# Kernel tuning notes

Measured on AMD Instinct MI355X. Metric: run time of the kernel, lower is better.

The kernel has to match this reference:

```python
import jax
import jax.numpy as jnp
from jax import lax

D_MODEL = 1024
BATCH = 2
SEQ = 8192
DEPTH = 4
DEC_BATCH = 32
DEC_SEQ = 1
PAST_LEN = 8192

N_HEADS = 8
HEAD_DIM = 64
D_ATTN = N_HEADS * HEAD_DIM
D_POOL = D_MODEL - D_ATTN
POOL_WINDOWS = (2, 4, 8, 16)
N_POOL_GROUPS = len(POOL_WINDOWS)
POOL_GROUP_DIM = D_POOL // N_POOL_GROUPS
POOL_BUF = max(POOL_WINDOWS) - 1
DILATION_PATTERNS = ((128, 1), (512, 4), (2048, 16))
MAX_WINDOW = max(w for w, _ in DILATION_PATTERNS)
BLOCK = 128
D_IN = 3 * D_ATTN + D_POOL
D_FF = 4 * D_MODEL
D_PLE = 256
EPS = 1e-6
NEG_INF = -1e30
ATTN_SCALE = HEAD_DIM ** -0.5


def rmsnorm(x, g):
    xf = x.astype(jnp.float32)
    y = xf * lax.rsqrt(jnp.mean(xf * xf, axis=-1, keepdims=True) + EPS)
    return (y * g.astype(jnp.float32)).astype(x.dtype)


def _project(xn, w_in):
    B, T, _ = xn.shape
    proj = xn @ w_in
    q = proj[..., :D_ATTN].reshape(B, T, N_HEADS, HEAD_DIM)
    k = proj[..., D_ATTN:2 * D_ATTN].reshape(B, T, N_HEADS, HEAD_DIM)
    v = proj[..., 2 * D_ATTN:3 * D_ATTN].reshape(B, T, N_HEADS, HEAD_DIM)
    u = proj[..., 3 * D_ATTN:]
    return q, k, v, u


def _dilated_attn_prompt(q, k, v, window, dil):
    B, S, H, E = q.shape
    span = window // dil
    lc = -(-S // (dil * BLOCK)) * BLOCK
    nb = lc // BLOCK
    pad = lc * dil - S

    def to_classes(t):
        t = jnp.pad(t, ((0, 0), (0, pad), (0, 0), (0, 0)))
        t = t.reshape(B, lc, dil, H, E).transpose(0, 2, 3, 1, 4)
        return t.reshape(B, dil, H, nb, BLOCK, E)

    def with_prev(t):
        prev = jnp.pad(t, ((0, 0), (0, 0), (0, 0), (1, 0), (0, 0), (0, 0)))[:, :, :, :nb]
        return jnp.concatenate([prev, t], axis=4)

    qb = to_classes(q)
    kb = with_prev(to_classes(k))
    vb = with_prev(to_classes(v))
    s = jnp.einsum('bdhnqe,bdhnke->bdhnqk', qb, kb).astype(jnp.float32) * ATTN_SCALE
    qi = jnp.arange(BLOCK)[:, None]
    kj = jnp.arange(2 * BLOCK)[None, :] - BLOCK
    rel = qi - kj
    key_idx = jnp.arange(nb)[:, None, None] * BLOCK + kj[None]
    mask = (rel >= 0) & (rel <= span) & (key_idx >= 0)
    s = jnp.where(mask, s, NEG_INF)
    m = jnp.max(s, axis=-1, keepdims=True)
    p = jnp.exp(s - m)
    den = jnp.sum(p, axis=-1)
    o = jnp.einsum('bdhnqk,bdhnke->bdhnqe', p, vb.astype(jnp.float32)) / den[..., None]
    lse = m[..., 0] + jnp.log(den)
    o = o.reshape(B, dil, H, lc, E).transpose(0, 3, 1, 2, 4).reshape(B, lc * dil, H, E)[:, :S]
    lse = lse.reshape(B, dil, H, lc).transpose(0, 3, 1, 2).reshape(B, lc * dil, H)[:, :S]
    return o, lse


def _dilated_attn_sample(q, k_ext, v_ext, window, dil):
    T = q.shape[1]
    n_hist = k_ext.shape[1] - T
    span = window // dil
    idx = (n_hist + jnp.arange(T))[:, None] - dil * jnp.arange(span + 1)[None, :]
    valid = idx >= 0
    idx = jnp.maximum(idx, 0)
    kg = k_ext[:, idx]
    vg = v_ext[:, idx]
    s = jnp.einsum('bthe,btkhe->bthk', q, kg).astype(jnp.float32) * ATTN_SCALE
    s = jnp.where(valid[None, :, None, :], s, NEG_INF)
    m = jnp.max(s, axis=-1, keepdims=True)
    p = jnp.exp(s - m)
    den = jnp.sum(p, axis=-1)
    o = jnp.einsum('bthk,btkhe->bthe', p, vg.astype(jnp.float32)) / den[..., None]
    lse = m[..., 0] + jnp.log(den)
    return o, lse


def _pool_mix(u_ext, n_new, pool_w, pool_scale):
    B, R, _ = u_ext.shape
    uf = u_ext.astype(jnp.float32)
    cs = jnp.pad(jnp.cumsum(uf, axis=1), ((0, 0), (1, 0), (0, 0)))
    rows = jnp.arange(R - n_new, R)
    cur = uf[:, R - n_new:]
    groups = []
    for g, w in enumerate(POOL_WINDOWS):
        sl = slice(g * POOL_GROUP_DIM, (g + 1) * POOL_GROUP_DIM)
        lo = jnp.maximum(rows + 1 - w, 0)
        cnt = (rows + 1 - lo).astype(jnp.float32)
        mean = (cs[:, rows + 1, sl] - cs[:, lo, sl]) / cnt[None, :, None]
        groups.append(mean - cur[..., sl])
    z = jnp.stack(groups, axis=2)
    y = jnp.einsum('bngc,gcd->bngd', z, pool_w.astype(jnp.float32))
    y = y.reshape(B, n_new, D_POOL) * pool_scale.astype(jnp.float32)
    return y.astype(u_ext.dtype)


def _mixer_out(outs, lses, pooled, w_out):
    wts = jax.nn.softmax(jnp.stack(lses, axis=0), axis=0)
    attn = jnp.einsum('gbth,gbthe->bthe', wts, jnp.stack(outs, axis=0))
    B, T = attn.shape[:2]
    attn = attn.reshape(B, T, D_ATTN).astype(pooled.dtype)
    return jnp.concatenate([attn, pooled], axis=-1) @ w_out


def _mlp(h, g, w_up, w_down):
    a = jax.nn.relu(rmsnorm(h, g) @ w_up)
    return (a * a) @ w_down


def _ple(h, p, g, w_gate, w_ple):
    gate = jax.nn.sigmoid(rmsnorm(h, g) @ w_gate)
    return (p @ w_ple) * gate


def setup_inputs(seed: int = 0) -> dict:
    key = jax.random.key(seed)
    ks = jax.random.split(key, 20)
    nrm = jax.random.normal
    w_buf = min(MAX_WINDOW, PAST_LEN)
    return {
        'x_prompt': nrm(ks[0], (BATCH, SEQ, D_MODEL), jnp.float32),
        'x_sample': nrm(ks[1], (DEC_BATCH, DEC_SEQ, D_MODEL), jnp.float32),
        'cache_attn_kv': nrm(ks[2], (DEPTH, DEC_BATCH, w_buf, 2, N_HEADS, HEAD_DIM), jnp.float32),
        'state_pool': nrm(ks[3], (DEPTH, DEC_BATCH, POOL_BUF, D_POOL), jnp.float32),
        'p_prompt': nrm(ks[4], (DEPTH, BATCH, SEQ, D_PLE), jnp.float32),
        'p_sample': nrm(ks[5], (DEPTH, DEC_BATCH, DEC_SEQ, D_PLE), jnp.float32),
        'norm_attn_g': 1.0 + 0.05 * nrm(ks[6], (DEPTH, D_MODEL), jnp.float32),
        'w_in': nrm(ks[7], (DEPTH, D_MODEL, D_IN), jnp.float32) * D_MODEL ** -0.5,
        'pool_w': nrm(ks[8], (DEPTH, N_POOL_GROUPS, POOL_GROUP_DIM, POOL_GROUP_DIM), jnp.float32) * POOL_GROUP_DIM ** -0.5,
        'pool_scale': 1.0 + 0.1 * nrm(ks[9], (DEPTH, D_POOL), jnp.float32),
        'w_out': nrm(ks[10], (DEPTH, D_MODEL, D_MODEL), jnp.float32) * D_MODEL ** -0.5,
        'norm_mlp_g': 1.0 + 0.05 * nrm(ks[11], (DEPTH, D_MODEL), jnp.float32),
        'w_up': nrm(ks[12], (DEPTH, D_MODEL, D_FF), jnp.float32) * D_MODEL ** -0.5,
        'w_down': nrm(ks[13], (DEPTH, D_FF, D_MODEL), jnp.float32) * D_FF ** -0.5,
        'ple_norm_g': 1.0 + 0.05 * nrm(ks[14], (DEPTH, D_MODEL), jnp.float32),
        'w_ple_gate': nrm(ks[15], (DEPTH, D_MODEL, D_MODEL), jnp.float32) * D_MODEL ** -0.5,
        'w_ple': nrm(ks[16], (DEPTH, D_PLE, D_MODEL), jnp.float32) * D_PLE ** -0.5,
        'final_norm_g': 1.0 + 0.05 * nrm(ks[17], (D_MODEL,), jnp.float32),
    }


def reference(x_prompt, x_sample, cache_attn_kv, state_pool, p_prompt, p_sample,
              norm_attn_g, w_in, pool_w, pool_scale, w_out, norm_mlp_g, w_up, w_down,
              ple_norm_g, w_ple_gate, w_ple, final_norm_g):
    hp = x_prompt
    hs = x_sample
    S = x_prompt.shape[1]
    T = x_sample.shape[1]
    kv_keep = min(MAX_WINDOW, S)
    kv_p_list, kv_s_list, pool_p_list, pool_s_list = [], [], [], []
    for i in range(DEPTH):
        q, k, v, u = _project(rmsnorm(hp, norm_attn_g[i]), w_in[i])
        outs, lses = [], []
        for window, dil in DILATION_PATTERNS:
            o, l = _dilated_attn_prompt(q, k, v, window, dil)
            outs.append(o)
            lses.append(l)
        pooled = _pool_mix(u, S, pool_w[i], pool_scale[i])
        hp = hp + _mixer_out(outs, lses, pooled, w_out[i])
        hp = hp + _mlp(hp, norm_mlp_g[i], w_up[i], w_down[i])
        hp = hp + _ple(hp, p_prompt[i], ple_norm_g[i], w_ple_gate[i], w_ple[i])
        kv_p_list.append(jnp.stack([k, v], axis=2)[:, S - kv_keep:])
        pool_p_list.append(u[:, S - POOL_BUF:])

        q, k, v, u = _project(rmsnorm(hs, norm_attn_g[i]), w_in[i])
        kv_c = cache_attn_kv[i].astype(k.dtype)
        k_ext = jnp.concatenate([kv_c[:, :, 0], k], axis=1)
        v_ext = jnp.concatenate([kv_c[:, :, 1], v], axis=1)
        outs, lses = [], []
        for window, dil in DILATION_PATTERNS:
            o, l = _dilated_attn_sample(q, k_ext, v_ext, window, dil)
            outs.append(o)
            lses.append(l)
        u_ext = jnp.concatenate([state_pool[i].astype(u.dtype), u], axis=1)
        pooled = _pool_mix(u_ext, T, pool_w[i], pool_scale[i])
        hs = hs + _mixer_out(outs, lses, pooled, w_out[i])
        hs = hs + _mlp(hs, norm_mlp_g[i], w_up[i], w_down[i])
        hs = hs + _ple(hs, p_sample[i], ple_norm_g[i], w_ple_gate[i], w_ple[i])
        kv_s_list.append(jnp.stack([k, v], axis=2))
        pool_s_list.append(u_ext[:, -POOL_BUF:])

    y_prompt = rmsnorm(hp, final_norm_g)
    y_sample = rmsnorm(hs, final_norm_g)
    kv_prompt = jnp.stack(kv_p_list, axis=0)
    kv_sample = jnp.stack(kv_s_list, axis=0)
    pool_prompt = jnp.stack(pool_p_list, axis=0)
    pool_sample = jnp.stack(pool_s_list, axis=0)
    return (y_prompt, y_sample, kv_prompt, kv_sample, pool_prompt, pool_sample)
```

## Files before the change

kernel.hip:

```cpp
#include <hip/hip_runtime.h>
#include <cstdio>
#include <cstdint>
#ifndef MK_SPLIT
#define MK_SPLIT 0
#endif
constexpr int NWAVES = 8;

constexpr int NL = 4, NB = 2, SEQ = 8192, M = NB * SEQ, D = 1024, DIN = 2048, DFF = 4096, DPLE = 256, SB = 32, WBUF = 2048, PBUF = 15, DP = 512;
constexpr float QSCALE = 0.125f * 1.4426950408889634f;
constexpr int N_PHASES = 2 + 6 * NL;
constexpr size_t O_YP = 0, O_YS = (size_t)M * D, O_KVP = O_YS + (size_t)SB * D, O_KVS = O_KVP + (size_t)NL * NB * WBUF * 1024, O_PP = O_KVS + (size_t)NL * SB * 1024,
                 O_PS = O_PP + (size_t)NL * NB * PBUF * DP, O_END = O_PS + (size_t)NL * SB * PBUF * DP;
static_assert(O_END == 34762752, "d_out size");

constexpr size_t MiB = 1u << 20, KiB = 1u << 10;
constexpr size_t WS_CTL = 0, CTL_ZERO_BYTES = 1 * MiB;
constexpr size_t WS_W = 2 * MiB, W_LAYER = 25 * MiB;
constexpr size_t W_IN = 0, W_OUT = 4 * MiB, W_UP = 6 * MiB, W_DN = 14 * MiB, W_GT = 22 * MiB, W_PL = 24 * MiB;
constexpr size_t WS_HB0 = 104 * MiB, WS_HB1 = 136 * MiB;
constexpr size_t WS_H = 168 * MiB;
constexpr size_t WS_QKVU = 232 * MiB;
constexpr size_t WS_AO = 296 * MiB;
constexpr size_t WS_ACT = 328 * MiB;
constexpr size_t WS_PE = 456 * MiB;
constexpr size_t WS_PB = 488 * MiB;
constexpr size_t WS_OPART = 520 * MiB;
constexpr size_t WS_LSE = 568 * MiB;
constexpr size_t WS_SS = 570 * MiB;
constexpr size_t WS_SMP = 572 * MiB;
constexpr size_t WS_END = 576 * MiB;
constexpr size_t SMP_HS = 0, SMP_HSB0 = 128 * KiB, SMP_HSB1 = 192 * KiB, SMP_QS = 256 * KiB, SMP_AOS = 320 * KiB, SMP_ACTS = 384 * KiB, SMP_PSB = 640 * KiB, SMP_SSS = 704 * KiB;
constexpr int CW_TMO = 0, CW_BAR = 4096;

constexpr int RING_OFF = 0, RING_BYTES = 131072;
constexpr int LDSCTL_OFF = RING_BYTES, MISC_OFF = LDSCTL_OFF + 320;
constexpr int LDS_BYTES = 147456;
static_assert(MISC_OFF + 128 <= LDS_BYTES, "LDS map");

#define GAS __attribute__((address_space(1)))
#define LAS __attribute__((address_space(3)))
typedef unsigned short bf16;
typedef unsigned v4u __attribute__((ext_vector_type(4)));
typedef unsigned v2u __attribute__((ext_vector_type(2)));
typedef float f32x4 __attribute__((ext_vector_type(4)));
typedef float f32x16 __attribute__((ext_vector_type(16)));
typedef short bf16x8 __attribute__((ext_vector_type(8)));
typedef short s16x4 __attribute__((ext_vector_type(4)));
typedef GAS unsigned gu32;
#define LDS_WAIT() asm volatile("s_waitcnt lgkmcnt(0)" ::: "memory")
#define VM_WAIT() asm volatile("s_waitcnt vmcnt(0)" ::: "memory")
__device__ __forceinline__ unsigned f2bf(float f) { unsigned u = __builtin_bit_cast(unsigned, f); return (u + 0x7fffu + ((u >> 16) & 1u)) >> 16; }
__device__ __forceinline__ unsigned pk2(float lo, float hi) { return f2bf(lo) | (f2bf(hi) << 16); }
__device__ __forceinline__ float bflo(unsigned w) { return __uint_as_float(w << 16); }
__device__ __forceinline__ float bfhi(unsigned w) { return __uint_as_float(w & 0xffff0000u); }
__device__ __forceinline__ float wave_sum(float v) {
// ... 55 lines not shown
    __device__ __forceinline__ void operator()(const f32x4 (&acc)[2][2][4][2], const Unit& u, int wr, int wc, int fr, int fq) const {
        asm volatile("" : "+v"(fr), "+v"(fq));
        bf16_t* O = (bf16_t*)(KWS() + WS_PE);
        const int row0 = u.pm * BM + wr * 64 + fr, col0 = u.pn * BM + wc * 32 + 8 * fq;
#pragma unroll
        for (int ai = 0; ai < 2; ++ai)
#pragma unroll
            for (int m = 0; m < 4; ++m) { bf16_t* rowp = O + (size_t)(row0 + ai * HALF + m * 16) * ldc + col0;
#pragma unroll
                for (int bj = 0; bj < 2; ++bj) *(u32x4*)(rowp + bj * HALF) = pack8(acc[ai][bj][m][0], acc[ai][bj][m][1]); }
    }
};
struct EpiProj {
    static constexpr bool PERM = true, AFTER_DRAIN = false;
    int l;
    __device__ __forceinline__ void operator()(const f32x4 (&acc)[2][2][4][2], const Unit& u, int wr, int wc, int fr, int fq) const {
        asm volatile("" : "+v"(fr), "+v"(fq));
        unsigned char* ws = KWS(); float* outp = KOUT();
        bf16_t* O = (bf16_t*)(ws + WS_QKVU); const float* ss = (const float*)(ws + WS_SS);
        float* kv_out = outp + O_KVP + (size_t)l * NB * WBUF * 1024; float* pool_out = outp + O_PP + (size_t)l * NB * PBUF * DP;
        const int row0 = u.pm * BM + wr * 64 + fr, col0 = u.pn * BM + wc * 32 + 8 * fq;
        const float sc = (u.pn < 2) ? QSCALE : 1.0f;
        const int b = u.pm >> 5, t0 = (u.pm & 31) * BM + wr * 64 + fr;
        const bool kvt = (u.pn >= 2) && (u.pn < 6) && ((u.pm & 31) >= 24);
        const bool plt = (u.pn >= 6) && ((u.pm & 31) == 31);
#pragma unroll
        for (int ai = 0; ai < 2; ++ai)
#pragma unroll
            for (int m = 0; m < 4; ++m) { const int row = row0 + ai * HALF + m * 16, t = t0 + ai * HALF + m * 16;
                const float rs = row_rstd(ss, row);
#pragma unroll
                for (int bj = 0; bj < 2; ++bj) { const int col = col0 + bj * HALF;
                    const f32x4 v0 = acc[ai][bj][m][0] * rs, v1 = acc[ai][bj][m][1] * rs;
                    *(u32x4*)(O + (size_t)row * 2048 + col) = pack8(v0 * sc, v1 * sc);
                    if (kvt) { float* p = kv_out + ((size_t)(b * 2048 + (t - 6144)) * 1024 + (col - 512)); *(f32x4*)p = v0; *(f32x4*)(p + 4) = v1; }
                    if (plt && t >= 8177) { float* p = pool_out + ((size_t)(b * 15 + (t - 8177)) * 512 + (col - 1536)); *(f32x4*)p = v0; *(f32x4*)(p + 4) = v1; } } }
    }
};
struct EpiUp {
    static constexpr bool PERM = true, AFTER_DRAIN = false;
    int l;
    __device__ __forceinline__ void operator()(const f32x4 (&acc)[2][2][4][2], const Unit& u, int wr, int wc, int fr, int fq) const {
        asm volatile("" : "+v"(fr), "+v"(fq));
        unsigned char* ws = KWS();
        bf16_t* O = (bf16_t*)(ws + WS_ACT); const float* ss = (const float*)(ws + WS_SS) + (size_t)M * 4;
        const int row0 = u.pm * BM + wr * 64 + fr, col0 = u.pn * BM + wc * 32 + 8 * fq;
#pragma unroll
        for (int ai = 0; ai < 2; ++ai)
#pragma unroll
            for (int m = 0; m < 4; ++m) { const int row = row0 + ai * HALF + m * 16;
                const float rs = row_rstd(ss, row);
#pragma unroll
                for (int bj = 0; bj < 2; ++bj) {
                    f32x4 v0 = acc[ai][bj][m][0] * rs, v1 = acc[ai][bj][m][1] * rs;
#pragma unroll
                    for (int e = 0; e < 4; ++e) { const float a = fmaxf(v0[e], 0.f), c = fmaxf(v1[e], 0.f); v0[e] = a * a; v1[e] = c * c; }
                    const u32x4 pk = pack8(v0, v1);
#ifdef REP_EPI4
                    for (int rep = 0; rep < REP_EPI4; ++rep) { asm volatile("" ::: "memory"); *(u32x4*)(O + (size_t)row * 4096 + col0 + bj * HALF) = pk; }
#else
                    *(u32x4*)(O + (size_t)row * 4096 + col0 + bj * HALF) = pk;
#endif
                    } }
    }
};
__device__ __forceinline__ void ss_finish(PG8_LAS unsigned char* lds, float* ssout, const Unit& u) {
    asm volatile("s_waitcnt lgkmcnt(0)" ::: "memory"); __builtin_amdgcn_s_barrier(); asm volatile("" ::: "memory");
// ... 309 lines not shown
    for (int r = 0; r < 2; ++r) {
#pragma unroll
        for (int j = 0; j < 4; ++j) s[r] += (v[r][j][0] * v[r][j][0] + v[r][j][1] * v[r][j][1]) + (v[r][j][2] * v[r][j][2] + v[r][j][3] * v[r][j][3]);
        s[r] = wave_sum(s[r]);
        v2u* o8 = (v2u*)(orow + r * dr * D) + lane;
#pragma unroll
        for (int j = 0; j < 4; ++j) { v2u o; o.x = pk2(v[r][j][0], v[r][j][1]); o.y = pk2(v[r][j][2], v[r][j][3]); o8[64 * j] = o; }
        if (lane < 4) ssrow[r * dr * 4 + lane] = (lane == 0) ? s[r] : 0.f;
    }
}
__device__ __forceinline__ void cvt_item4(const float* __restrict__ src, bf16* __restrict__ dst, int item, int lane) {
    const size_t idx = (size_t)item * 2048 + lane * 8;
    f32x4 a[4], b[4];
#pragma unroll
    for (int j = 0; j < 4; ++j) { a[j] = *(const f32x4*)(src + idx + 512 * j); b[j] = *(const f32x4*)(src + idx + 512 * j + 4); }
#pragma unroll
    for (int j = 0; j < 4; ++j) { v4u o; o.x = pk2(a[j][0], a[j][1]); o.y = pk2(a[j][2], a[j][3]); o.z = pk2(b[j][0], b[j][1]); o.w = pk2(b[j][2], b[j][3]); *(v4u*)(dst + idx + 512 * j) = o; }
}
__device__ __forceinline__ void final_row(const float* __restrict__ hrow, float rstd, const float* __restrict__ gf, float* __restrict__ yrow, int lane) {
#pragma unroll
    for (int j = 0; j < 4; ++j) { const f32x4 v = ((const f32x4*)hrow + lane)[64 * j], gg = ((const f32x4*)gf + lane)[64 * j]; ((f32x4*)yrow + lane)[64 * j] = v * rstd * gg; }
}

__device__ __forceinline__ void final_row_bf(const bf16* __restrict__ hrow, float rstd, const float* __restrict__ gf, float* __restrict__ yrow, int lane) {
#pragma unroll
    for (int j = 0; j < 2; ++j) { const v4u x = ((const v4u*)hrow + lane)[64 * j]; const f32x4 g0 = ((const f32x4*)gf)[(64 * j + lane) * 2], g1 = ((const f32x4*)gf)[(64 * j + lane) * 2 + 1];
        f32x4 a = {bflo(x.x), bfhi(x.x), bflo(x.y), bfhi(x.y)}, b = {bflo(x.z), bfhi(x.z), bflo(x.w), bfhi(x.w)};
        ((f32x4*)yrow)[(64 * j + lane) * 2] = a * rstd * g0; ((f32x4*)yrow)[(64 * j + lane) * 2 + 1] = b * rstd * g1; }
}

__device__ __forceinline__ int crow(int i, int hi) { return (i & 3) + 8 * (i >> 2) + 4 * hi; }
__device__ __forceinline__ s16x4 vtr(LAS unsigned char* p) { typedef short v4i16_t __attribute__((ext_vector_type(4))); return __builtin_bit_cast(s16x4, __builtin_amdgcn_ds_read_tr16_b64_v4i16((LAS v4i16_t*)p)); }
__device__ __forceinline__ unsigned cvtpk(float lo, float hi) { typedef float f2 __attribute__((ext_vector_type(2))); typedef __bf16 b2 __attribute__((ext_vector_type(2))); f2 v = {lo, hi}; b2 b = __builtin_convertvector(v, b2); return __builtin_bit_cast(unsigned, b); }
__device__ __forceinline__ void attn_tile(const bf16* __restrict__ X  , int h, int dsh, int r, int c0, LAS unsigned char* vst  ,
                                          bf16* __restrict__ OP  , float* __restrict__ LS  , int lane) {
    const int r32 = lane & 31, hi = lane >> 5;
    const int nskip = (c0 < 128) ? ((128 - c0) >> 5) : 0;
    const float NEG = -1e30f;
    bf16x8 qf[4];
    { const bf16* qp = X + (size_t)(((c0 + r32) << dsh) + r) * 2048 + h * 64 + 8 * hi;
#pragma unroll
      for (int ds = 0; ds < 4; ++ds) qf[ds] = *(const bf16x8*)(qp + 16 * ds); }
    f32x16 s[5];
#pragma unroll
    for (int blk = 0; blk < 5; ++blk) {
        if (blk >= nskip) {
            const int kc = c0 - 128 + 32 * blk + r32;
            const bf16* kp = X + (size_t)((kc << dsh) + r) * 2048 + 512 + h * 64 + 8 * hi;
            f32x16 a;
#pragma unroll
            for (int i = 0; i < 16; ++i) a[i] = 0.f;
#pragma unroll
            for (int ds = 0; ds < 4; ++ds) a = __builtin_amdgcn_mfma_f32_32x32x16_bf16(*(const bf16x8*)(kp + 16 * ds), qf[ds], a, 0, 0, 0);
            s[blk] = a;
        } else {
#pragma unroll
            for (int i = 0; i < 16; ++i) s[blk][i] = NEG;
        }
    }
#pragma unroll
    for (int i = 0; i < 16; ++i) { const int kr = crow(i, hi); if (kr < r32) s[0][i] = NEG; if (kr > r32) s[4][i] = NEG; }
    float m = s[4][0];
#pragma unroll
    for (int blk = 0; blk < 5; ++blk)
#pragma unroll
        for (int i = 0; i < 16; ++i) m = fmaxf(m, s[blk][i]);
    m = fmaxf(m, __shfl_xor(m, 32));
    float l = 0.f;
#pragma unroll
    for (int blk = 0; blk < 5; ++blk)
#pragma unroll
        for (int i = 0; i < 16; ++i) { const float p = __builtin_amdgcn_exp2f(s[blk][i] - m); s[blk][i] = p; l += p; }
    l += __shfl_xor(l, 32);
    f32x16 o[2];
#pragma unroll
    for (int i = 0; i < 16; ++i) { o[0][i] = 0.f; o[1][i] = 0.f; }
    const int vrow8 = (lane >> 2) & 7, vc = (lane & 3) + 4 * (lane >> 5);
    const int vb = (4 * hi + ((lane & 15) >> 2)) * 64 + ((lane >> 4) & 1) * 32 + (lane & 3) * 8;
#pragma unroll
    for (int blk = 0; blk < 5; ++blk) {
        if (blk >= nskip) {
            LAS unsigned char* buf = vst + (blk & 1) * 4096;
            const int kb = c0 - 128 + 32 * blk;
            v4u vv[4];
#pragma unroll
            for (int i = 0; i < 4; ++i) { const int kc = kb + 8 * i + vrow8; vv[i] = *(const v4u*)(X + (size_t)((kc << dsh) + r) * 2048 + 1024 + h * 64 + 8 * vc); }
#pragma unroll
            for (int i = 0; i < 4; ++i) *(LAS v4u*)(buf + i * 1024 + lane * 16) = vv[i];
            LDS_WAIT(); asm volatile("" ::: "memory");
#pragma unroll
            for (int s2 = 0; s2 < 2; ++s2) {
                v4u pw; pw.x = cvtpk(s[blk][8 * s2 + 0], s[blk][8 * s2 + 1]); pw.y = cvtpk(s[blk][8 * s2 + 2], s[blk][8 * s2 + 3]); pw.z = cvtpk(s[blk][8 * s2 + 4], s[blk][8 * s2 + 5]); pw.w = cvtpk(s[blk][8 * s2 + 6], s[blk][8 * s2 + 7]);
                const bf16x8 pf = __builtin_bit_cast(bf16x8, pw);
#pragma unroll
                for (int d0 = 0; d0 < 2; ++d0) {
                    const s16x4 a = vtr(buf + vb + (2 * s2) * 1024 + d0 * 512), b = vtr(buf + vb + (2 * s2 + 1) * 1024 + d0 * 512);
                    const bf16x8 vf = (bf16x8){a[0], a[1], a[2], a[3], b[0], b[1], b[2], b[3]};
                    o[d0] = __builtin_amdgcn_mfma_f32_32x32x16_bf16(vf, pf, o[d0], 0, 0, 0);
                }
            }
            LDS_WAIT(); asm volatile("" ::: "memory");
        }
    }
    const float inv = 1.0f / l;
    const int tq = ((c0 + r32) << dsh) + r;
    bf16* op = OP + (size_t)tq * 512 + h * 64 + 4 * hi;
#pragma unroll
    for (int d0 = 0; d0 < 2; ++d0)
#pragma unroll
        for (int gq = 0; gq < 4; ++gq) { v2u w; w.x = cvtpk(o[d0][4 * gq] * inv, o[d0][4 * gq + 1] * inv); w.y = cvtpk(o[d0][4 * gq + 2] * inv, o[d0][4 * gq + 3] * inv); *(v2u*)(op + 32 * d0 + 8 * gq) = w; }
    if (hi == 0) LS[(size_t)tq * 8 + h] = m + __builtin_amdgcn_logf(l);
}
__device__ __forceinline__ void merge_z_unit(const bf16* __restrict__ QKVU, const bf16* __restrict__ OPART, const float* __restrict__ LSE, bf16* __restrict__ AO, int b, int h, int T0, int tid) {
    const int ch = tid & 7, tg = tid >> 3;
    const int w = 2 << (h >> 1);
    const size_t rowb = (size_t)b * SEQ;
    const bf16* ub = QKVU + rowb * 2048 + 1536 + h * 64 + 8 * ch;
    float sacc[8];
#pragma unroll
    for (int e = 0; e < 8; ++e) sacc[e] = 0.f;
    const int tfirst = T0 + 8 * tg;
    for (int j = 1; j < w; ++j) { const int tt = tfirst - j; if (tt >= 0) { const v4u x = *(const v4u*)(ub + (size_t)tt * 2048);
        sacc[0] += bflo(x.x); sacc[1] += bfhi(x.x); sacc[2] += bflo(x.y); sacc[3] += bfhi(x.y); sacc[4] += bflo(x.z); sacc[5] += bfhi(x.z); sacc[6] += bflo(x.w); sacc[7] += bfhi(x.w); } }
#pragma unroll 1
    for (int i = 0; i < 8; ++i) {
        const int t = tfirst + i; const size_t row = rowb + t;
        const float l0 = LSE[((size_t)0 * M + row) * 8 + h], l1 = LSE[((size_t)1 * M + row) * 8 + h], l2 = LSE[((size_t)2 * M + row) * 8 + h];
        const float mx = fmaxf(l0, fmaxf(l1, l2));
        float w0 = __builtin_amdgcn_exp2f(l0 - mx), w1 = __builtin_amdgcn_exp2f(l1 - mx), w2 = __builtin_amdgcn_exp2f(l2 - mx);
        const float inv = 1.0f / (w0 + w1 + w2); w0 *= inv; w1 *= inv; w2 *= inv;
        const v4u a0 = *(const v4u*)(OPART + ((size_t)0 * M + row) * 512 + h * 64 + 8 * ch), a1 = *(const v4u*)(OPART + ((size_t)1 * M + row) * 512 + h * 64 + 8 * ch), a2 = *(const v4u*)(OPART + ((size_t)2 * M + row) * 512 + h * 64 + 8 * ch);
        v4u oa;
        oa.x = pk2(w0 * bflo(a0.x) + w1 * bflo(a1.x) + w2 * bflo(a2.x), w0 * bfhi(a0.x) + w1 * bfhi(a1.x) + w2 * bfhi(a2.x));
        oa.y = pk2(w0 * bflo(a0.y) + w1 * bflo(a1.y) + w2 * bflo(a2.y), w0 * bfhi(a0.y) + w1 * bfhi(a1.y) + w2 * bfhi(a2.y));
        oa.z = pk2(w0 * bflo(a0.z) + w1 * bflo(a1.z) + w2 * bflo(a2.z), w0 * bfhi(a0.z) + w1 * bfhi(a1.z) + w2 * bfhi(a2.z));
        oa.w = pk2(w0 * bflo(a0.w) + w1 * bflo(a1.w) + w2 * bflo(a2.w), w0 * bfhi(a0.w) + w1 * bfhi(a1.w) + w2 * bfhi(a2.w));
        *(v4u*)(AO + row * 1024 + h * 64 + 8 * ch) = oa;
        const v4u x = *(const v4u*)(ub + (size_t)t * 2048);
        float u8[8] = {bflo(x.x), bfhi(x.x), bflo(x.y), bfhi(x.y), bflo(x.z), bfhi(x.z), bflo(x.w), bfhi(x.w)};
#pragma unroll
        for (int e = 0; e < 8; ++e) sacc[e] += u8[e];
        const float rc = 1.0f / (float)((t + 1 < w) ? (t + 1) : w);
        v4u oz; oz.x = pk2(sacc[0] * rc - u8[0], sacc[1] * rc - u8[1]); oz.y = pk2(sacc[2] * rc - u8[2], sacc[3] * rc - u8[3]); oz.z = pk2(sacc[4] * rc - u8[4], sacc[5] * rc - u8[5]); oz.w = pk2(sacc[6] * rc - u8[6], sacc[7] * rc - u8[7]);
        *(v4u*)(AO + row * 1024 + 512 + h * 64 + 8 * ch) = oz;
        const int td = t + 1 - w;
        if (td >= 0) { const v4u y = *(const v4u*)(ub + (size_t)td * 2048);
            sacc[0] -= bflo(y.x); sacc[1] -= bfhi(y.x); sacc[2] -= bflo(y.y); sacc[3] -= bfhi(y.y); sacc[4] -= bflo(y.z); sacc[5] -= bfhi(y.z); sacc[6] -= bflo(y.w); sacc[7] -= bfhi(y.w); }
    }
}

__device__ __forceinline__ void sample_attn_unit(const float* __restrict__ ckv  , const float* __restrict__ spool  ,
                                                 const float* __restrict__ QS, const float* __restrict__ kvnew  , float* __restrict__ psout  ,
                                                 bf16* __restrict__ AOS, int bs, int h, LAS float* red, int wave, int lane, int tid) {
    const int ks = lane >> 4, d4 = lane & 15;
    const f32x4 q4 = *(const f32x4*)(QS + bs * 512 + h * 64 + 4 * d4);
    const float* cb = ckv + (size_t)bs * 2048 * 1024 + h * 64 + 4 * d4;
    const float* nk = kvnew + bs * 1024 + h * 64 + 4 * d4;
    float sc[13]; f32x4 vv[13];
#pragma unroll
    for (int i = 0; i < 13; ++i) {
        const int idx = wave * 52 + i * 4 + ks; const bool valid = idx < 387;
        const int g = (idx >= 258) ? 2 : ((idx >= 129) ? 1 : 0), j = idx - g * 129;
        const float* kp = (valid && j > 0) ? (cb + (size_t)(2048 - (j << (2 * g))) * 1024) : nk;
        const f32x4 k4 = *(const f32x4*)kp; vv[i] = *(const f32x4*)(kp + 512);
        float d = (q4[0] * k4[0] + q4[1] * k4[1]) + (q4[2] * k4[2] + q4[3] * k4[3]);
        d += __shfl_xor(d, 1); d += __shfl_xor(d, 2); d += __shfl_xor(d, 4); d += __shfl_xor(d, 8);
        sc[i] = valid ? d : -1e30f;
    }
    float m = sc[0];
#pragma unroll
    for (int i = 1; i < 13; ++i) m = fmaxf(m, sc[i]);
    m = fmaxf(m, __shfl_xor(m, 16)); m = fmaxf(m, __shfl_xor(m, 32));
    float l = 0.f; f32x4 o = {0.f, 0.f, 0.f, 0.f};
#pragma unroll
    for (int i = 0; i < 13; ++i) { const float p = __builtin_amdgcn_exp2f(sc[i] - m); l += p; o += vv[i] * p; }
    l += __shfl_xor(l, 16); l += __shfl_xor(l, 32);
#pragma unroll
    for (int e = 0; e < 4; ++e) { o[e] += __shfl_xor(o[e], 16); o[e] += __shfl_xor(o[e], 32); }
    if (ks == 0) *(LAS f32x4*)(red + wave * 68 + 4 * d4) = o;
    if (lane == 0) { red[wave * 68 + 64] = m; red[wave * 68 + 65] = l; }
    __syncthreads();
// ... 38 lines not shown
#pragma unroll
    for (int a = 0; a < 2; ++a)
#pragma unroll
        for (int c = 0; c < 4; ++c)
#pragma unroll
            for (int i = 0; i < 4; ++i) red[(wave * 32 + 16 * a + 4 * kq + i) * 64 + 16 * c + r16] = acc[a][c][i];
    __syncthreads();
    const int row = tid >> 4, c4 = (tid & 15) * 4;
    f32x4 sum = (f32x4){0.f, 0.f, 0.f, 0.f};
#pragma unroll
    for (int w = 0; w < 8; ++w) sum += *(const LAS f32x4*)(red + (w * 32 + row) * 64 + c4);
    return sum;
}
__device__ __forceinline__ float srstd(const float* __restrict__ sss, int row) {
    const f32x4* p = (const f32x4*)(sss + row * 16); const f32x4 a = p[0] + p[1] + p[2] + p[3];
    return __builtin_amdgcn_rsqf(((a[0] + a[1]) + (a[2] + a[3])) * (1.0f / 1024.0f) + 1e-6f);
}
__device__ __forceinline__ void sss_put(float* __restrict__ sss, int row, int task, const f32x4 o, int tid) {
    float q = (o[0] * o[0] + o[1] * o[1]) + (o[2] * o[2] + o[3] * o[3]);
    q += __shfl_xor(q, 1); q += __shfl_xor(q, 2); q += __shfl_xor(q, 4); q += __shfl_xor(q, 8);
    if ((tid & 15) == 0) sss[row * 16 + task] = q;
}

struct Args { const float* in[18]; float* out; unsigned char* ws; int ph_lo, ph_hi; };
#define IN(k) (lo <= (k) && (k) < hi)
#ifndef REP_P0
#define REP_P0 1
#endif
#ifndef REP_P1
#define REP_P1 1
#endif
#ifndef REP_P2
#define REP_P2 1
#endif
#ifndef REP_P2S
#define REP_P2S 1
#endif
#ifndef REP_P4
#define REP_P4 1
#endif
#ifndef REP_P3
#define REP_P3 1
#endif
#ifndef REP_P5
#define REP_P5 1
#endif
#ifndef REP_P6
#define REP_P6 1
#endif
#ifndef REP_PE
#define REP_PE 1
#endif
#ifndef REP_S1
#define REP_S1 1
#endif
#ifndef REP_S4
#define REP_S4 1
#endif
#define SEAM(k) do { if (IN((k) + 1)) { bar.bar = (unsigned*)(KWS() + WS_CTL) + CW_BAR; xcd_barrier(bar); } } while (0)
#define PH_TID() int lane = (int)__builtin_amdgcn_mbcnt_hi(~0u, __builtin_amdgcn_mbcnt_lo(~0u, 0u)); asm volatile("" : "+v"(lane)); const int tid = wave * 64 + lane;
template <int L> __device__ __forceinline__ void layer_phases(LAS unsigned char* lds, const int lo, const int hi, const int G, const int bx, const int wave, XcdBarrier& bar) {
    constexpr int l = L;
    LAS float* red0 = (LAS float*)(lds + RING_OFF); LAS float* red1 = (LAS float*)(lds + RING_OFF + 65536);
        const int pb = 1 + 6 * l;
        if (IN(pb + 0)) {
            PH_TID();
            for (int rep = 0; rep < REP_S1; ++rep)
            if (bx < DIN / 64) {
                unsigned char* ws = KWS(); float* outp = KOUT();
                const bf16* hsbx = (const bf16*)(ws + WS_SMP + ((l & 1) ? SMP_HSB1 : SMP_HSB0));
                for (int t = bx; t < DIN / 64; t += G) {
                    const f32x4 v = sg_tile<D>(hsbx, (const bf16*)(ws + WS_W + l * W_LAYER + W_IN), t * 64, red0, wave, lane, tid) * srstd((const float*)(ws + WS_SMP + SMP_SSS), tid >> 4);
                    const int row = tid >> 4, col = t * 64 + (tid & 15) * 4;
                    if (col < 512) *(f32x4*)((float*)(ws + WS_SMP + SMP_QS) + row * 512 + col) = v * QSCALE;
                    else if (col < 1536) *(f32x4*)(outp + O_KVS + (size_t)l * SB * 1024 + row * 1024 + (col - 512)) = v;
                    else *(f32x4*)(outp + O_PS + (size_t)l * SB * PBUF * DP + (size_t)(row * 15 + 14) * 512 + (col - 1536)) = v;
                    __syncthreads();
                }
            }
            unsigned char* ws = KWS();
            pg8::Gemm g{(const bf16*)(ws + ((l & 1) ? WS_HB1 : WS_HB0)), (const bf16*)(ws + WS_W + l * W_LAYER + W_IN), M, DIN, D}; pg8::StaticOrder S; S.init(M, DIN, G, bx);
            pg8::EpiProj E{l};
            for (int rep = 0; rep < REP_P1; ++rep)
            pg8::gemm_phase<pg8::EpiProj, pg8::StaticOrder, true, true>(lds + RING_OFF, g, S, E, wave);
            SEAM(pb + 0);
        }
        if (IN(pb + 1)) {
            PH_TID();
            { unsigned char* ws = KWS(); float* outp = KOUT();
              const float* cache_kv = KIN(2) + (size_t)l * SB * 2048 * 1024; const float* state_pool = KIN(3) + (size_t)l * SB * PBUF * DP;
              for (int rep = 0; rep < REP_P2S; ++rep)
              for (int su = bx; su < SB * 8; su += G)
                sample_attn_unit(cache_kv, state_pool, (const float*)(ws + WS_SMP + SMP_QS), outp + O_KVS + (size_t)l * SB * 1024, outp + O_PS + (size_t)l * SB * PBUF * DP, (bf16*)(ws + WS_SMP + SMP_AOS), su >> 3, su & 7, red0, wave, lane, tid); }
            { unsigned char* ws = KWS();
              const bf16* QKVU = (const bf16*)(ws + WS_QKVU); bf16* OPART = (bf16*)(ws + WS_OPART); float* LSE = (float*)(ws + WS_LSE);
              for (int rep = 0; rep < REP_P2; ++rep)
              for (int uid = bx; uid < 256; uid += G) {
                const int h = uid & 7, bc = uid >> 3, b = bc >> 4, T0 = (bc & 15) * 512;
                const bf16* X = QKVU + (size_t)b * SEQ * 2048;
                LAS unsigned char* vst = lds + RING_OFF + 8192 + wave * 8192;
                for (int tile = wave; tile < 48; tile += 8) {
                    const int gp = tile >> 4, idx = tile & 15;
                    int dsh, r, c0;
                    if (gp == 0) { dsh = 0; r = 0; c0 = T0 + 32 * idx; }
                    else if (gp == 1) { dsh = 2; r = idx & 3; c0 = (T0 >> 2) + 32 * (idx >> 2); }
                    else { dsh = 4; r = idx; c0 = T0 >> 4; }
                    attn_tile(X, h, dsh, r, c0, vst, OPART + ((size_t)gp * M + (size_t)b * SEQ) * 512, LSE + ((size_t)gp * M + (size_t)b * SEQ) * 8, lane);
                }
                VM_WAIT(); __syncthreads();
                merge_z_unit(QKVU, OPART, LSE, (bf16*)(ws + WS_AO), b, h, T0, tid);
              } }
            SEAM(pb + 1);
        }
        if (IN(pb + 2)) {
            PH_TID();
            if (bx < D / 64) {
                unsigned char* ws = KWS();
                float* HS = (float*)(ws + WS_SMP + SMP_HS); bf16* hsbx = (bf16*)(ws + WS_SMP + ((l & 1) ? SMP_HSB1 : SMP_HSB0));
                for (int t = bx; t < D / 64; t += G) {
                    const f32x4 s = sg_tile<D>((const bf16*)(ws + WS_SMP + SMP_AOS), (const bf16*)(ws + WS_W + l * W_LAYER + W_OUT), t * 64, red0, wave, lane, tid);
                    const int row = tid >> 4, col = t * 64 + (tid & 15) * 4;
                    const f32x4 o = *(const f32x4*)(HS + row * D + col) + s;
                    *(f32x4*)(HS + row * D + col) = o; v2u w; w.x = pk2(o[0], o[1]); w.y = pk2(o[2], o[3]); *(v2u*)(hsbx + row * D + col) = w;
                    sss_put((float*)(ws + WS_SMP + SMP_SSS) + 512, row, t, o, tid);
                    __syncthreads();
                }
            }
            unsigned char* ws = KWS();
            pg8::Gemm g{(const bf16*)(ws + WS_AO), (const bf16*)(ws + WS_W + l * W_LAYER + W_OUT), M, D, D}; pg8::StaticOrder S; S.init(M, D, G, bx);
            for (int rep = 0; rep < REP_P3; ++rep) {
            pg8::EpiRes E{l, 0, rep < REP_P3 - 1};
            pg8::gemm_phase<pg8::EpiRes, pg8::StaticOrder, false, true>(lds + RING_OFF, g, S, E, wave); }
            SEAM(pb + 2);
        }
        if (IN(pb + 3)) {
            PH_TID();
            for (int rep = 0; rep < REP_S4; ++rep)
            if (bx < DFF / 64) {
                unsigned char* ws = KWS();
                bf16* ACTS = (bf16*)(ws + WS_SMP + SMP_ACTS);
                for (int t = bx; t < DFF / 64; t += G) {
                    const f32x4 s = sg_tile<D>((const bf16*)(ws + WS_SMP + ((l & 1) ? SMP_HSB1 : SMP_HSB0)), (const bf16*)(ws + WS_W + l * W_LAYER + W_UP), t * 64, red0, wave, lane, tid) * srstd((const float*)(ws + WS_SMP + SMP_SSS) + 512, tid >> 4);
                    const int row = tid >> 4, col = t * 64 + (tid & 15) * 4;
// ... 153 lines not shown
```

Baseline: 2.348 ms.

## Stage attention K/V through async global-to-LDS DMA with double buffering

The dilated attention tile now loads Q, K and V blocks with global_load_lds_dwordx4 into swizzled, double-buffered LDS slots, issuing the next blocks' DMA while MFMAs run on the current one. Output is written through LDS so global stores are coalesced. The merge/pooling unit is restructured to batch its loads up front and use a templated sliding window per pooling width. The WS_AO workspace moves to 200 MiB, and repeat macros are added for profiling. The aim is to hide global-load latency in the attention phase, at the cost of more LDS per wave and hand-written waitcnt bookkeeping that must match the DMA issue order.

```diff
diff --git a/kernel.hip b/kernel.hip
--- a/kernel.hip
+++ b/kernel.hip
@@ -20,7 +20,8 @@
 constexpr size_t WS_HB0 = 104 * MiB, WS_HB1 = 136 * MiB;
 constexpr size_t WS_H = 168 * MiB;
 constexpr size_t WS_QKVU = 232 * MiB;
-constexpr size_t WS_AO = 296 * MiB;
+constexpr int QP = 2048;
+constexpr size_t WS_AO = 200 * MiB;
 constexpr size_t WS_ACT = 328 * MiB;
 constexpr size_t WS_PE = 456 * MiB;
 constexpr size_t WS_PB = 488 * MiB;
@@ -142,7 +143,7 @@
 #pragma unroll
                 for (int bj = 0; bj < 2; ++bj) { const int col = col0 + bj * HALF;
                     const f32x4 v0 = acc[ai][bj][m][0] * rs, v1 = acc[ai][bj][m][1] * rs;
-                    *(u32x4*)(O + (size_t)row * 2048 + col) = pack8(v0 * sc, v1 * sc);
+                    *(u32x4*)(O + (size_t)row * QP + col) = pack8(v0 * sc, v1 * sc);
                     if (kvt) { float* p = kv_out + ((size_t)(b * 2048 + (t - 6144)) * 1024 + (col - 512)); *(f32x4*)p = v0; *(f32x4*)(p + 4) = v1; }
                     if (plt && t >= 8177) { float* p = pool_out + ((size_t)(b * 15 + (t - 8177)) * 512 + (col - 1536)); *(f32x4*)p = v0; *(f32x4*)(p + 4) = v1; } } }
     }
@@ -518,31 +519,54 @@
 __device__ __forceinline__ int crow(int i, int hi) { return (i & 3) + 8 * (i >> 2) + 4 * hi; }
 __device__ __forceinline__ s16x4 vtr(LAS unsigned char* p) { typedef short v4i16_t __attribute__((ext_vector_type(4))); return __builtin_bit_cast(s16x4, __builtin_amdgcn_ds_read_tr16_b64_v4i16((LAS v4i16_t*)p)); }
 __device__ __forceinline__ unsigned cvtpk(float lo, float hi) { typedef float f2 __attribute__((ext_vector_type(2))); typedef __bf16 b2 __attribute__((ext_vector_type(2))); f2 v = {lo, hi}; b2 b = __builtin_convertvector(v, b2); return __builtin_bit_cast(unsigned, b); }
-__device__ __forceinline__ void attn_tile(const bf16* __restrict__ X  , int h, int dsh, int r, int c0, LAS unsigned char* vst  ,
+__device__ __forceinline__ void glds16(const void* gsrc, unsigned lds_dst) { unsigned keep;
+    asm volatile("s_mov_b32 %0, m0\n\ts_mov_b32 m0, %2\n\ts_nop 0\n\tglobal_load_lds_dwordx4 %1, off\n\ts_mov_b32 m0, %0" : "=&s"(keep) : "v"(gsrc), "s"(lds_dst) : "memory"); }
+#define VMW(n) asm volatile("s_waitcnt vmcnt(" #n ")" ::: "memory")
+__device__ __forceinline__ void attn_tile(const bf16* __restrict__ X  , int h, int dsh, int r, int c0, LAS unsigned char* wst  ,
                                           bf16* __restrict__ OP  , float* __restrict__ LS  , int lane) {
+    asm volatile("" : "+v"(lane));
     const int r32 = lane & 31, hi = lane >> 5;
     const int nskip = (c0 < 128) ? ((128 - c0) >> 5) : 0;
     const float NEG = -1e30f;
+    LAS unsigned char* kst = wst; LAS unsigned char* vst = wst + 8192;
+    const unsigned kst_a = (unsigned)__builtin_amdgcn_readfirstlane((int)(size_t)kst), vst_a = kst_a + 8192u;
+    const int krow8 = lane >> 3, vrow8 = (lane >> 2) & 7;
+    const bf16* kcol = X + (size_t)r * QP + h * 64;
+    const bf16* vcol = X + (size_t)r * QP + 1024 + h * 64 + 8 * ((lane & 3) + 4 * (lane >> 5));
+#define DMA_K(blk, slot) do { _Pragma("unroll") for (int i_ = 0; i_ < 4; ++i_) { const int row_ = 8 * i_ + krow8; int kc_ = c0 - 128 + 32 * (blk) + row_; kc_ = kc_ < 0 ? 0 : kc_; \
+        glds16(kcol + 512 + ((size_t)kc_ << dsh) * QP + 8 * ((lane & 7) ^ ((row_ >> 1) & 7)), kst_a + (slot) * 4096u + i_ * 1024u); } } while (0)
+#define DMA_V(blk, slot) do { _Pragma("unroll") for (int i_ = 0; i_ < 4; ++i_) { int kc_ = c0 - 128 + 32 * (blk) + 8 * i_ + vrow8; kc_ = kc_ < 0 ? 0 : kc_; \
+        glds16(vcol + ((size_t)kc_ << dsh) * QP, vst_a + (slot) * 4096u + i_ * 1024u); } } while (0)
+#pragma unroll
+    for (int i = 0; i < 4; ++i) { const int row = 8 * i + krow8; glds16(kcol + ((size_t)(c0 + row) << dsh) * QP + 8 * ((lane & 7) ^ ((row >> 1) & 7)), vst_a + 4096u + i * 1024u); }
+    DMA_K(0, 0); DMA_K(1, 1); DMA_V(0, 0);
+    const int fsw = (r32 >> 1) & 7;
     bf16x8 qf[4];
-    { const bf16* qp = X + (size_t)(((c0 + r32) << dsh) + r) * 2048 + h * 64 + 8 * hi;
-#pragma unroll
-      for (int ds = 0; ds < 4; ++ds) qf[ds] = *(const bf16x8*)(qp + 16 * ds); }
+    VMW(12);
+#pragma unroll
+    for (int ds = 0; ds < 4; ++ds) qf[ds] = *(const LAS bf16x8*)(vst + 4096 + r32 * 128 + 16 * ((2 * ds + hi) ^ fsw));
+    LDS_WAIT(); asm volatile("" ::: "memory");
+    DMA_V(1, 1);
     f32x16 s[5];
 #pragma unroll
     for (int blk = 0; blk < 5; ++blk) {
-        if (blk >= nskip) {
-            const int kc = c0 - 128 + 32 * blk + r32;
-            const bf16* kp = X + (size_t)((kc << dsh) + r) * 2048 + 512 + h * 64 + 8 * hi;
-            f32x16 a;
-#pragma unroll
-            for (int i = 0; i < 16; ++i) a[i] = 0.f;
-#pragma unroll
-            for (int ds = 0; ds < 4; ++ds) a = __builtin_amdgcn_mfma_f32_32x32x16_bf16(*(const bf16x8*)(kp + 16 * ds), qf[ds], a, 0, 0, 0);
-            s[blk] = a;
-        } else {
-#pragma unroll
-            for (int i = 0; i < 16; ++i) s[blk][i] = NEG;
+        if (blk < 2) VMW(12); else if (blk < 4) VMW(4); else VMW(0);
+        bf16x8 kf[4];
+#pragma unroll
+        for (int ds = 0; ds < 4; ++ds) kf[ds] = *(const LAS bf16x8*)(kst + (blk & 1) * 4096 + r32 * 128 + 16 * ((2 * ds + hi) ^ fsw));
+        LDS_WAIT(); asm volatile("" ::: "memory");
+        if (blk + 2 < 5) DMA_K(blk + 2, blk & 1);
+        f32x16 a;
+#pragma unroll
+        for (int i = 0; i < 16; ++i) a[i] = 0.f;
+#pragma unroll
+        for (int ds = 0; ds < 4; ++ds) a = __builtin_amdgcn_mfma_f32_32x32x16_bf16(kf[ds], qf[ds], a, 0, 0, 0);
+        if (blk < 4) {
+            const bool dead = blk < nskip;
+#pragma unroll
+            for (int i = 0; i < 16; ++i) a[i] = dead ? NEG : a[i];
         }
+        s[blk] = a;
     }
 #pragma unroll
     for (int i = 0; i < 16; ++i) { const int kr = crow(i, hi); if (kr < r32) s[0][i] = NEG; if (kr > r32) s[4][i] = NEG; }
@@ -561,78 +585,92 @@
     f32x16 o[2];
 #pragma unroll
     for (int i = 0; i < 16; ++i) { o[0][i] = 0.f; o[1][i] = 0.f; }
-    const int vrow8 = (lane >> 2) & 7, vc = (lane & 3) + 4 * (lane >> 5);
     const int vb = (4 * hi + ((lane & 15) >> 2)) * 64 + ((lane >> 4) & 1) * 32 + (lane & 3) * 8;
 #pragma unroll
     for (int blk = 0; blk < 5; ++blk) {
-        if (blk >= nskip) {
-            LAS unsigned char* buf = vst + (blk & 1) * 4096;
-            const int kb = c0 - 128 + 32 * blk;
-            v4u vv[4];
-#pragma unroll
-            for (int i = 0; i < 4; ++i) { const int kc = kb + 8 * i + vrow8; vv[i] = *(const v4u*)(X + (size_t)((kc << dsh) + r) * 2048 + 1024 + h * 64 + 8 * vc); }
-#pragma unroll
-            for (int i = 0; i < 4; ++i) *(LAS v4u*)(buf + i * 1024 + lane * 16) = vv[i];
-            LDS_WAIT(); asm volatile("" ::: "memory");
-#pragma unroll
-            for (int s2 = 0; s2 < 2; ++s2) {
-                v4u pw; pw.x = cvtpk(s[blk][8 * s2 + 0], s[blk][8 * s2 + 1]); pw.y = cvtpk(s[blk][8 * s2 + 2], s[blk][8 * s2 + 3]); pw.z = cvtpk(s[blk][8 * s2 + 4], s[blk][8 * s2 + 5]); pw.w = cvtpk(s[blk][8 * s2 + 6], s[blk][8 * s2 + 7]);
-                const bf16x8 pf = __builtin_bit_cast(bf16x8, pw);
-#pragma unroll
-                for (int d0 = 0; d0 < 2; ++d0) {
-                    const s16x4 a = vtr(buf + vb + (2 * s2) * 1024 + d0 * 512), b = vtr(buf + vb + (2 * s2 + 1) * 1024 + d0 * 512);
-                    const bf16x8 vf = (bf16x8){a[0], a[1], a[2], a[3], b[0], b[1], b[2], b[3]};
-                    o[d0] = __builtin_amdgcn_mfma_f32_32x32x16_bf16(vf, pf, o[d0], 0, 0, 0);
-                }
-            }
-            LDS_WAIT(); asm volatile("" ::: "memory");
+        if (blk == 2 || blk == 3) VMW(4); else if (blk == 4) VMW(0);
+        LAS unsigned char* buf = vst + (blk & 1) * 4096;
+        bf16x8 vf[2][2];
+#pragma unroll
+        for (int s2 = 0; s2 < 2; ++s2)
+#pragma unroll
+            for (int d0 = 0; d0 < 2; ++d0) { const s16x4 a = vtr(buf + vb + (2 * s2) * 1024 + d0 * 512), b = vtr(buf + vb + (2 * s2 + 1) * 1024 + d0 * 512); vf[s2][d0] = (bf16x8){a[0], a[1], a[2], a[3], b[0], b[1], b[2], b[3]}; }
+        LDS_WAIT(); asm volatile("" ::: "memory");
+        if (blk + 2 < 5) DMA_V(blk + 2, blk & 1);
+#pragma unroll
+        for (int s2 = 0; s2 < 2; ++s2) {
+            v4u pw; pw.x = cvtpk(s[blk][8 * s2 + 0], s[blk][8 * s2 + 1]); pw.y = cvtpk(s[blk][8 * s2 + 2], s[blk][8 * s2 + 3]); pw.z = cvtpk(s[blk][8 * s2 + 4], s[blk][8 * s2 + 5]); pw.w = cvtpk(s[blk][8 * s2 + 6], s[blk][8 * s2 + 7]);
+            const bf16x8 pf = __builtin_bit_cast(bf16x8, pw);
+#pragma unroll
+            for (int d0 = 0; d0 < 2; ++d0) o[d0] = __builtin_amdgcn_mfma_f32_32x32x16_bf16(vf[s2][d0], pf, o[d0], 0, 0, 0);
         }
     }
     const float inv = 1.0f / l;
     const int tq = ((c0 + r32) << dsh) + r;
-    bf16* op = OP + (size_t)tq * 512 + h * 64 + 4 * hi;
 #pragma unroll
     for (int d0 = 0; d0 < 2; ++d0)
 #pragma unroll
-        for (int gq = 0; gq < 4; ++gq) { v2u w; w.x = cvtpk(o[d0][4 * gq] * inv, o[d0][4 * gq + 1] * inv); w.y = cvtpk(o[d0][4 * gq + 2] * inv, o[d0][4 * gq + 3] * inv); *(v2u*)(op + 32 * d0 + 8 * gq) = w; }
+        for (int gq = 0; gq < 4; ++gq) { v2u w; w.x = cvtpk(o[d0][4 * gq] * inv, o[d0][4 * gq + 1] * inv); w.y = cvtpk(o[d0][4 * gq + 2] * inv, o[d0][4 * gq + 3] * inv);
+            *(LAS v2u*)(kst + r32 * 128 + 16 * ((4 * d0 + gq) ^ (r32 & 7)) + 8 * hi) = w; }
+    LDS_WAIT(); asm volatile("" ::: "memory");
+#pragma unroll
+    for (int i = 0; i < 4; ++i) { const int row = 8 * i + krow8; const v4u x = *(const LAS v4u*)(kst + i * 1024 + lane * 16);
+        *(v4u*)(OP + (size_t)(((c0 + row) << dsh) + r) * 512 + h * 64 + 8 * ((lane & 7) ^ (row & 7))) = x; }
+    LDS_WAIT(); asm volatile("" ::: "memory");
     if (hi == 0) LS[(size_t)tq * 8 + h] = m + __builtin_amdgcn_logf(l);
+}
+#undef DMA_K
+#undef DMA_V
+template <int W> __device__ __forceinline__ void z_part(const bf16* __restrict__ ub  , bf16* __restrict__ zb  , int tfirst) {
+    v4u rows[W + 7];
+#pragma unroll
+    for (int k = 0; k < W + 7; ++k) { const int tt = tfirst - (W - 1) + k; const v4u x = *(const v4u*)(ub + (size_t)(tt < 0 ? 0 : tt) * QP); rows[k] = tt < 0 ? (v4u){0u, 0u, 0u, 0u} : x; }
+    __builtin_amdgcn_sched_barrier(0);
+    float sacc[8];
+#pragma unroll
+    for (int e = 0; e < 8; ++e) sacc[e] = 0.f;
+#pragma unroll
+    for (int k = 0; k < W - 1; ++k) { const v4u x = rows[k];
+        sacc[0] += bflo(x.x); sacc[1] += bfhi(x.x); sacc[2] += bflo(x.y); sacc[3] += bfhi(x.y); sacc[4] += bflo(x.z); sacc[5] += bfhi(x.z); sacc[6] += bflo(x.w); sacc[7] += bfhi(x.w); }
+#pragma unroll
+    for (int i = 0; i < 8; ++i) {
+        const int t = tfirst + i; const v4u x = rows[W - 1 + i];
+        const float u8[8] = {bflo(x.x), bfhi(x.x), bflo(x.y), bfhi(x.y), bflo(x.z), bfhi(x.z), bflo(x.w), bfhi(x.w)};
+#pragma unroll
+        for (int e = 0; e < 8; ++e) sacc[e] += u8[e];
+        const float rc = 1.0f / (float)((t + 1 < W) ? (t + 1) : W);
+        v4u oz; oz.x = pk2(sacc[0] * rc - u8[0], sacc[1] * rc - u8[1]); oz.y = pk2(sacc[2] * rc - u8[2], sacc[3] * rc - u8[3]); oz.z = pk2(sacc[4] * rc - u8[4], sacc[5] * rc - u8[5]); oz.w = pk2(sacc[6] * rc - u8[6], sacc[7] * rc - u8[7]);
+        *(v4u*)(zb + (size_t)t * 1024) = oz;
+        const v4u y = rows[i];
+        sacc[0] -= bflo(y.x); sacc[1] -= bfhi(y.x); sacc[2] -= bflo(y.y); sacc[3] -= bfhi(y.y); sacc[4] -= bflo(y.z); sacc[5] -= bfhi(y.z); sacc[6] -= bflo(y.w); sacc[7] -= bfhi(y.w);
+    }
 }
 __device__ __forceinline__ void merge_z_unit(const bf16* __restrict__ QKVU, const bf16* __restrict__ OPART, const float* __restrict__ LSE, bf16* __restrict__ AO, int b, int h, int T0, int tid) {
     const int ch = tid & 7, tg = tid >> 3;
-    const int w = 2 << (h >> 1);
     const size_t rowb = (size_t)b * SEQ;
-    const bf16* ub = QKVU + rowb * 2048 + 1536 + h * 64 + 8 * ch;
-    float sacc[8];
-#pragma unroll
-    for (int e = 0; e < 8; ++e) sacc[e] = 0.f;
     const int tfirst = T0 + 8 * tg;
-    for (int j = 1; j < w; ++j) { const int tt = tfirst - j; if (tt >= 0) { const v4u x = *(const v4u*)(ub + (size_t)tt * 2048);
-        sacc[0] += bflo(x.x); sacc[1] += bfhi(x.x); sacc[2] += bflo(x.y); sacc[3] += bfhi(x.y); sacc[4] += bflo(x.z); sacc[5] += bfhi(x.z); sacc[6] += bflo(x.w); sacc[7] += bfhi(x.w); } }
-#pragma unroll 1
-    for (int i = 0; i < 8; ++i) {
-        const int t = tfirst + i; const size_t row = rowb + t;
-        const float l0 = LSE[((size_t)0 * M + row) * 8 + h], l1 = LSE[((size_t)1 * M + row) * 8 + h], l2 = LSE[((size_t)2 * M + row) * 8 + h];
-        const float mx = fmaxf(l0, fmaxf(l1, l2));
-        float w0 = __builtin_amdgcn_exp2f(l0 - mx), w1 = __builtin_amdgcn_exp2f(l1 - mx), w2 = __builtin_amdgcn_exp2f(l2 - mx);
+    { float ls[8][3]; v4u a[8][3];
+#pragma unroll
+      for (int i = 0; i < 8; ++i)
+#pragma unroll
+        for (int g = 0; g < 3; ++g) { const size_t row = (size_t)g * M + rowb + tfirst + i; ls[i][g] = LSE[row * 8 + h]; a[i][g] = *(const v4u*)(OPART + row * 512 + h * 64 + 8 * ch); }
+      __builtin_amdgcn_sched_barrier(0);
+#pragma unroll
+      for (int i = 0; i < 8; ++i) {
+        const float mx = fmaxf(ls[i][0], fmaxf(ls[i][1], ls[i][2]));
+        float w0 = __builtin_amdgcn_exp2f(ls[i][0] - mx), w1 = __builtin_amdgcn_exp2f(ls[i][1] - mx), w2 = __builtin_amdgcn_exp2f(ls[i][2] - mx);
         const float inv = 1.0f / (w0 + w1 + w2); w0 *= inv; w1 *= inv; w2 *= inv;
-        const v4u a0 = *(const v4u*)(OPART + ((size_t)0 * M + row) * 512 + h * 64 + 8 * ch), a1 = *(const v4u*)(OPART + ((size_t)1 * M + row) * 512 + h * 64 + 8 * ch), a2 = *(const v4u*)(OPART + ((size_t)2 * M + row) * 512 + h * 64 + 8 * ch);
+        const v4u a0 = a[i][0], a1 = a[i][1], a2 = a[i][2];
         v4u oa;
         oa.x = pk2(w0 * bflo(a0.x) + w1 * bflo(a1.x) + w2 * bflo(a2.x), w0 * bfhi(a0.x) + w1 * bfhi(a1.x) + w2 * bfhi(a2.x));
         oa.y = pk2(w0 * bflo(a0.y) + w1 * bflo(a1.y) + w2 * bflo(a2.y), w0 * bfhi(a0.y) + w1 * bfhi(a1.y) + w2 * bfhi(a2.y));
         oa.z = pk2(w0 * bflo(a0.z) + w1 * bflo(a1.z) + w2 * bflo(a2.z), w0 * bfhi(a0.z) + w1 * bfhi(a1.z) + w2 * bfhi(a2.z));
         oa.w = pk2(w0 * bflo(a0.w) + w1 * bflo(a1.w) + w2 * bflo(a2.w), w0 * bfhi(a0.w) + w1 * bfhi(a1.w) + w2 * bfhi(a2.w));
-        *(v4u*)(AO + row * 1024 + h * 64 + 8 * ch) = oa;
-        const v4u x = *(const v4u*)(ub + (size_t)t * 2048);
-        float u8[8] = {bflo(x.x), bfhi(x.x), bflo(x.y), bfhi(x.y), bflo(x.z), bfhi(x.z), bflo(x.w), bfhi(x.w)};
-#pragma unroll
-        for (int e = 0; e < 8; ++e) sacc[e] += u8[e];
-        const float rc = 1.0f / (float)((t + 1 < w) ? (t + 1) : w);
-        v4u oz; oz.x = pk2(sacc[0] * rc - u8[0], sacc[1] * rc - u8[1]); oz.y = pk2(sacc[2] * rc - u8[2], sacc[3] * rc - u8[3]); oz.z = pk2(sacc[4] * rc - u8[4], sacc[5] * rc - u8[5]); oz.w = pk2(sacc[6] * rc - u8[6], sacc[7] * rc - u8[7]);
-        *(v4u*)(AO + row * 1024 + 512 + h * 64 + 8 * ch) = oz;
-        const int td = t + 1 - w;
-        if (td >= 0) { const v4u y = *(const v4u*)(ub + (size_t)td * 2048);
-            sacc[0] -= bflo(y.x); sacc[1] -= bfhi(y.x); sacc[2] -= bflo(y.y); sacc[3] -= bfhi(y.y); sacc[4] -= bflo(y.z); sacc[5] -= bfhi(y.z); sacc[6] -= bflo(y.w); sacc[7] -= bfhi(y.w); }
-    }
+        *(v4u*)(AO + (rowb + tfirst + i) * 1024 + h * 64 + 8 * ch) = oa;
+      } }
+    const bf16* ub = QKVU + rowb * QP + 1536 + h * 64 + 8 * ch; bf16* zb = AO + rowb * 1024 + 512 + h * 64 + 8 * ch;
+    const int wsel = h >> 1;
+    if (wsel == 0) z_part<2>(ub, zb, tfirst); else if (wsel == 1) z_part<4>(ub, zb, tfirst); else if (wsel == 2) z_part<8>(ub, zb, tfirst); else z_part<16>(ub, zb, tfirst);
 }
 
 __device__ __forceinline__ void sample_attn_unit(const float* __restrict__ ckv  , const float* __restrict__ spool  ,
@@ -737,6 +775,12 @@
 #endif
 #ifndef REP_P2
 #define REP_P2 1
+#endif
+#ifndef REP_P2T
+#define REP_P2T 1
+#endif
+#ifndef REP_P2M
+#define REP_P2M 1
 #endif
 #ifndef REP_P2S
 #define REP_P2S 1
@@ -802,9 +846,11 @@
               for (int rep = 0; rep < REP_P2; ++rep)
               for (int uid = bx; uid < 256; uid += G) {
                 const int h = uid & 7, bc = uid >> 3, b = bc >> 4, T0 = (bc & 15) * 512;
-                const bf16* X = QKVU + (size_t)b * SEQ * 2048;
-                LAS unsigned char* vst = lds + RING_OFF + 8192 + wave * 8192;
+                const bf16* X = QKVU + (size_t)b * SEQ * QP;
+                LAS unsigned char* vst = lds + RING_OFF + wave * 16384;
+                for (int rept = 0; rept < REP_P2T; ++rept)
                 for (int tile = wave; tile < 48; tile += 8) {
+                    asm volatile("" ::: "memory");
                     const int gp = tile >> 4, idx = tile & 15;
                     int dsh, r, c0;
                     if (gp == 0) { dsh = 0; r = 0; c0 = T0 + 32 * idx; }
@@ -813,7 +859,8 @@
                     attn_tile(X, h, dsh, r, c0, vst, OPART + ((size_t)gp * M + (size_t)b * SEQ) * 512, LSE + ((size_t)gp * M + (size_t)b * SEQ) * 8, lane);
                 }
                 VM_WAIT(); __syncthreads();
-                merge_z_unit(QKVU, OPART, LSE, (bf16*)(ws + WS_AO), b, h, T0, tid);
+                for (int repm = 0; repm < REP_P2M; ++repm) { asm volatile("" ::: "memory");
+                merge_z_unit(QKVU, OPART, LSE, (bf16*)(ws + WS_AO), b, h, T0, tid); }
               } }
             SEAM(pb + 1);
         }
```

Measured after the change: 2.285 ms. 1.03x faster.
